# Optimization experiments

Hardware: AMD Instinct MI355X
Metric: run time of the kernel (lower is better)

The kernel has to match this reference:

```python
import math
import jax, jax.numpy as jnp
from jax import lax

D_MODEL = 2048
BATCH = 1
SEQ = 16384
DEPTH = 4
DEC_BATCH = 2
DEC_SEQ = 4096

D_HY = D_MODEL // 4
D_S5 = D_MODEL // 4
D_ML = D_MODEL - D_HY - D_S5
MIX_W = D_HY + D_S5 + D_ML
HY_ORDER = 2
HY_EMB = 33
HY_BANDS = (HY_EMB - 1) // 2
HY_FILT = 64
HY_FAST_DECAY = 0.3
HY_SLOW_DECAY = 1.5
HY_TARGET = 1e-2
S5_GROUP = 16
S5_G = D_S5 // S5_GROUP
S5_P = 64
S5_DT_MIN = 1e-3
S5_DT_MAX = 1e-1
ML_HEADS = 4
ML_DH = D_ML // ML_HEADS
ML_CHUNK = 64
D_FF = 4 * D_MODEL
CONV_W = 3
N_CONV = 3 * D_HY + 2 * D_ML
P_IN = N_CONV + D_S5 + 2 * D_ML + 4 * ML_HEADS
EPS = 1e-6
F32 = jnp.float32


def rms_norm(x, g):
    xf = x.astype(F32)
    y = xf * lax.rsqrt(jnp.mean(xf * xf, axis=-1, keepdims=True) + EPS)
    return (y * g.astype(F32)).astype(x.dtype)


def short_conv(x, w, b):
    L = x.shape[1]
    half = CONV_W // 2
    xp = jnp.pad(x, ((0, 0), (half, CONV_W - 1 - half), (0, 0)))
    out = b
    for j in range(CONV_W):
        out = out + xp[:, j:j + L] * w[j]
    return out


def hyena_filters(L, w1, b1, freq, w2, b2, w3):
    t = jnp.linspace(0.0, 1.0, L, dtype=F32)[:, None]
    w = 2.0 * math.pi * jnp.arange(L, dtype=F32)[:, None] / L
    f = jnp.linspace(1e-4, HY_BANDS - 1, HY_BANDS, dtype=F32)[None, :]
    z = jnp.concatenate([t, jnp.cos(f * w), -jnp.sin(f * w)], axis=-1)
    fr = freq.astype(F32)
    h = jnp.sin(fr * (z @ w1.astype(F32) + b1.astype(F32)))
    h = jnp.sin(fr * (h @ w2.astype(F32) + b2.astype(F32)))
    h = (h @ w3.astype(F32)).reshape(L, HY_ORDER, 2, D_HY)
    deltas = jnp.abs(jnp.linspace(math.log(HY_TARGET) / HY_SLOW_DECAY,
                                  math.log(HY_TARGET) / HY_FAST_DECAY, D_HY, dtype=F32))
    h = h * jnp.exp(-t * deltas)[:, None, None, :]
    fwd = h[:, :, 0]
    bwd = h[1:, :, 1][::-1]
    k = jnp.concatenate([fwd, jnp.zeros((1, HY_ORDER, D_HY), F32), bwd], axis=0)
    k = k * lax.rsqrt(jnp.sum(k * k, axis=0, keepdims=True) + EPS)
    return jnp.fft.rfft(k, axis=0)


def hyena_mixer(hy, kf, skip):
    L = hy.shape[1]
    v, x1, x2 = jnp.split(hy.astype(F32), 3, axis=-1)
    z = v
    for o, gate in enumerate((x1, x2)):
        zf = jnp.fft.rfft(z, n=2 * L, axis=1)
        conv = jnp.fft.irfft(zf * kf[None, :, o], n=2 * L, axis=1)[:, :L]
        z = gate * (conv + skip[o].astype(F32) * z)
    return z


def _lin_combine(e1, e2):
    a1, b1 = e1
    a2, b2 = e2
    return a1 * a2, a2 * b1 + b2


def s5_direction(u, lam_re, lam_im, log_dt, b_re, b_im, c_re, c_im, reverse):
    lam = lax.complex(jnp.minimum(lam_re.astype(F32), -1e-4), lam_im.astype(F32))
    dt = jnp.exp(log_dt.astype(F32))[:, None]
    a_bar = jnp.exp(lam * dt)
    b_bar = ((a_bar - 1.0) / lam)[..., None] * lax.complex(b_re.astype(F32), b_im.astype(F32))
    bu = jnp.einsum('blgh,gph->blgp', u.astype(jnp.complex64), b_bar)
    a = jnp.broadcast_to(a_bar, bu.shape)
    _, xs = lax.associative_scan(_lin_combine, (a, bu), axis=1, reverse=reverse)
    c = lax.complex(c_re.astype(F32), c_im.astype(F32))
    return jnp.real(jnp.einsum('blgp,ghp->blgh', xs, c))


def s5_mixer(u, lam_re, lam_im, log_dt, b_re, b_im, c_re, c_im, d, glu_w, glu_b):
    B_, L, _ = u.shape
    uf = u.astype(F32)
    ug = uf.reshape(B_, L, S5_G, S5_GROUP)
    y = s5_direction(ug, lam_re[0], lam_im[0], log_dt[0], b_re[0], b_im[0], c_re[0], c_im[0], False)
    y = y + s5_direction(ug, lam_re[1], lam_im[1], log_dt[1], b_re[1], b_im[1], c_re[1], c_im[1], True)
    y = y.reshape(B_, L, D_S5) + d.astype(F32) * uf
    g = jax.nn.gelu(y)
    val, gate = jnp.split(g @ glu_w.astype(F32) + glu_b.astype(F32), 2, axis=-1)
    return val * jax.nn.sigmoid(gate)


def mlstm_direction(q, k, v, ig, fg):
    B_, NH, L, DH = q.shape
    nc = L // ML_CHUNK

    def chunks(t):
        return jnp.moveaxis(t.reshape((B_, NH, nc, ML_CHUNK) + t.shape[3:]), 2, 0)

    b = jnp.cumsum(chunks(jax.nn.log_sigmoid(fg)), axis=-1)
    causal = jnp.tril(jnp.ones((ML_CHUNK, ML_CHUNK), dtype=bool))

    def step(carry, inp):
        c, n, m = carry
        qc, kc, vc, ic, bc = inp
        g = bc + m[..., None]
        dmat = bc[..., :, None] - bc[..., None, :] + ic[..., None, :]
        dmat = jnp.where(causal, dmat, -jnp.inf)
        mt = jnp.maximum(g, jnp.max(dmat, axis=-1))
        inter = jnp.exp(g - mt)
        s = jnp.einsum('bhtd,bhsd->bhts', qc, kc) * jnp.exp(dmat - mt[..., None])
        num = inter[..., None] * jnp.einsum('bhtk,bhkv->bhtv', qc, c) + jnp.einsum('bhts,bhsv->bhtv', s, vc)
        den = inter * jnp.einsum('bhtk,bhk->bht', qc, n) + jnp.sum(s, axis=-1)
        h = num / jnp.maximum(jnp.abs(den), jnp.exp(-mt))[..., None]
        b_last = bc[..., -1]
        a = b_last[..., None] - bc + ic
        m_new = jnp.maximum(b_last + m, jnp.max(a, axis=-1))
        decay = jnp.exp(b_last + m - m_new)
        wgt = jnp.exp(a - m_new[..., None])
        c = decay[..., None, None] * c + jnp.einsum('bhtk,bhtv->bhkv', kc * wgt[..., None], vc)
        n = decay[..., None] * n + jnp.einsum('bht,bhtk->bhk', wgt, kc)
        return (c, n, m_new), h

    init = (jnp.zeros((B_, NH, DH, DH), F32), jnp.zeros((B_, NH, DH), F32), jnp.zeros((B_, NH), F32))
    _, h = lax.scan(step, init, (chunks(q), chunks(k), chunks(v), chunks(ig), b))
    return jnp.moveaxis(h, 0, 2).reshape(B_, NH, L, DH)


def mlstm_mixer(qk, v, o, gates, gate_b, norm_g):
    B_, L, _ = v.shape
    qk = jax.nn.silu(qk.astype(F32))

    def heads(t):
        return t.reshape(B_, L, ML_HEADS, ML_DH).transpose(0, 2, 1, 3)

    q = heads(qk[..., :D_ML])
    k = heads(qk[..., D_ML:]) * (ML_DH ** -0.5)
    vv = heads(v.astype(F32))
    g = (gates.astype(F32) + gate_b.astype(F32).reshape(-1)).reshape(B_, L, 4, ML_HEADS).transpose(2, 0, 3, 1)
    h_f = mlstm_direction(q, k, vv, g[0], g[1])
    flip = lambda t: jnp.flip(t, axis=2)
    h_b = flip(mlstm_direction(flip(q), flip(k), flip(vv), flip(g[2]), flip(g[3])))
    h = (h_f + h_b).transpose(0, 2, 1, 3)
    h = rms_norm(h, norm_g.reshape(ML_HEADS, ML_DH)).reshape(B_, L, D_ML)
    return h * jax.nn.sigmoid(o.astype(F32))


def encoder_layer(x, ln_g, w_in, conv_w, conv_b, hy_w1, hy_b1, hy_freq, hy_w2, hy_b2, hy_w3, hy_skip,
                  s5_lam_re, s5_lam_im, s5_log_dt, s5_b_re, s5_b_im, s5_c_re, s5_c_im, s5_d,
                  s5_glu_w, s5_glu_b, ml_gate_b, group_norm, w_out, mlp_w1, mlp_w2):
    L = x.shape[1]
    h = rms_norm(x, ln_g[0])
    proj = h @ w_in
    conv = short_conv(proj[..., :N_CONV], conv_w, conv_b)
    hy_in = conv[..., :3 * D_HY]
    qk = conv[..., 3 * D_HY:]
    s = N_CONV
    u_s5 = proj[..., s:s + D_S5]
    s += D_S5
    v_ml = proj[..., s:s + D_ML]
    s += D_ML
    o_ml = proj[..., s:s + D_ML]
    s += D_ML
    g_ml = proj[..., s:]
    kf = hyena_filters(L, hy_w1, hy_b1, hy_freq, hy_w2, hy_b2, hy_w3)
    y_hy = rms_norm(hyena_mixer(hy_in, kf, hy_skip), group_norm[:D_HY])
    y_s5 = rms_norm(s5_mixer(u_s5, s5_lam_re, s5_lam_im, s5_log_dt, s5_b_re, s5_b_im, s5_c_re, s5_c_im,
                             s5_d, s5_glu_w, s5_glu_b), group_norm[D_HY:D_HY + D_S5])
    y_ml = mlstm_mixer(qk, v_ml, o_ml, g_ml, ml_gate_b, group_norm[D_HY + D_S5:])
    mix = jnp.concatenate([y_hy, y_s5, y_ml], axis=-1).astype(x.dtype) @ w_out
    x = x + rms_norm(mix, ln_g[1])
    h = rms_norm(x, ln_g[2])
    f = jnp.square(jax.nn.relu(h @ mlp_w1)) @ mlp_w2
    return x + rms_norm(f, ln_g[3])


def setup_inputs(seed: int = 0) -> dict:
    key = jax.random.key(seed)
    ks = jax.random.split(key, 32)

    def nrm(k, shape, scale):
        return scale * jax.random.normal(k, shape, F32)

    n_idx = jnp.arange(S5_P, dtype=F32)
    gb = nrm(ks[23], (DEPTH, 4, ML_HEADS), 0.1)
    gb = gb + jnp.array([0.0, 1.0, 0.0, 1.0], F32)[:, None] * jnp.linspace(3.0, 6.0, ML_HEADS, dtype=F32)[None, :]
    return {
        "x_prompt": nrm(ks[0], (BATCH, SEQ, D_MODEL), 1.0),
        "x_sample": nrm(ks[1], (DEC_BATCH, DEC_SEQ, D_MODEL), 1.0),
        "ln_g": 1.0 + nrm(ks[2], (DEPTH, 4, D_MODEL), 0.05),
        "w_in": nrm(ks[3], (DEPTH, D_MODEL, P_IN), D_MODEL ** -0.5),
        "conv_w": nrm(ks[4], (DEPTH, CONV_W, N_CONV), CONV_W ** -0.5),
        "conv_b": nrm(ks[5], (DEPTH, N_CONV), 0.02),
        "hy_w1": nrm(ks[6], (DEPTH, HY_EMB, HY_FILT), HY_EMB ** -0.5),
        "hy_b1": nrm(ks[7], (DEPTH, HY_FILT), 0.1),
        "hy_freq": 1.0 + nrm(ks[8], (DEPTH, HY_FILT), 0.05),
        "hy_w2": nrm(ks[9], (DEPTH, HY_FILT, HY_FILT), HY_FILT ** -0.5),
        "hy_b2": nrm(ks[10], (DEPTH, HY_FILT), 0.1),
        "hy_w3": nrm(ks[11], (DEPTH, HY_FILT, HY_ORDER * 2 * D_HY), HY_FILT ** -0.5),
        "hy_skip": nrm(ks[12], (DEPTH, HY_ORDER, D_HY), 0.3),
        "s5_lam_re": -0.5 + nrm(ks[13], (DEPTH, 2, S5_G, S5_P), 0.01),
# ... rest of the reference not shown
```

## Files before the change

kernel.hip:

```cpp
#include <hip/hip_runtime.h>
#include <hip/hip_cooperative_groups.h>
#include <cstdio>
namespace cg = cooperative_groups;
#ifndef PROBE
#define PROBE 0
#endif
__device__ __forceinline__ int launder_tid() { int t = (int)threadIdx.x; asm volatile("" : "+v"(t)); return t; }
__device__ __forceinline__ int launder_bid() { int t = (int)blockIdx.x; asm volatile("" : "+s"(t)); return t; }
namespace pg8 {
#define PG8_LAS __attribute__((address_space(3)))
typedef unsigned short bf16_t;
typedef short bf16x8 __attribute__((ext_vector_type(8)));
typedef float f32x4 __attribute__((ext_vector_type(4)));
typedef unsigned u32x4 __attribute__((ext_vector_type(4)));
constexpr int BM = 256, BK = 64, HALF = 128, HTB = HALF * BK * 2  , STAGE_BYTES = 8 * HTB, NXCD = 8, WGM = 8;

__host__ __device__ __forceinline__ int lds_byte(int r, int c) { const int st = (r >> 4) * 2 + (c >> 5), rr = r & 15, cc = c & 31, ob = rr * 64 + cc * 2; return st * 1024 + (ob ^ (((ob >> 9) & 1) << 5)); }
__host__ __device__ __forceinline__ void stage_rc(int b, int& R, int& C) { const int st = b / 1024, sb = b % 1024, swz = sb ^ (((sb >> 9) & 1) << 5); R = (st >> 1) * 16 + swz / 64; C = (st & 1) * 32 + (swz % 64) / 2; }
__host__ __device__ __forceinline__ int perm32(int rho) { const int n = rho >> 4, i = rho & 15; return 8 * (i >> 2) + 4 * n + (i & 3); }

struct Unit { int pm, pn; };
struct Gemm { const bf16_t* A; const bf16_t* Bt; int M, N, K; };

struct StaticOrder {
// ... 271 lines not shown
    const int tid = launder_tid();
#pragma unroll
    for (int i = 0; i < 8; ++i) { const int kk = (tid >> 4) + 32 * i, nn4 = (tid & 15) * 4;
        const float4 v = *(const float4*)(src + (size_t)(k0 + kk) * ldsrc + srccol0 + nn4);
        tl[(nn4 + 0) * 257 + kk] = v.x; tl[(nn4 + 1) * 257 + kk] = v.y; tl[(nn4 + 2) * 257 + kk] = v.z; tl[(nn4 + 3) * 257 + kk] = v.w; }
    __syncthreads();
#pragma unroll
    for (int i = 0; i < 4; ++i) { const int item = i * NT + tid, nn = item >> 5, ks = (item & 31) * 8; const float* r = tl + nn * 257 + ks;
      uint4 w; w.x = pk2(r[0], r[1]); w.y = pk2(r[2], r[3]); w.z = pk2(r[4], r[5]); w.w = pk2(r[6], r[7]);
      *(uint4*)(dst + (size_t)(n0 + nn) * K + k0 + ks) = w; }
    __syncthreads();
}
constexpr int CVT_EARLY = 768 + 32 + 256, CVT_ALL = CVT_EARLY + 2048;
__device__ __forceinline__ void convert_tile(const Args& a, int l, int t, float* tl);
constexpr int CVT_WIN = 768;
__device__ void convert_weights(const Args& a, int l, unsigned char* lds) {
    for (int t = launder_bid() + (l == 0 ? 0 : CVT_WIN); t < CVT_EARLY; t += gridDim.x) convert_tile(a, l, t, (float*)lds);
}
__device__ __forceinline__ void convert_tile(const Args& a, int l, int t, float* tl) {
    unsigned char* wb = a.ws + WS_WB;
    const int T0 = 768, T1 = T0 + 32, T2 = T1 + 256, T3 = T2 + 1024;
    {
        if (t < T0) { const int kt = t & 7, ntile = t >> 3; cvt_tile(a.in[3] + (size_t)l * DM * PIN, PIN, kt * 256, ntile * 64, (bf16_t*)(wb + WB_WIN), DM, ntile * 64, tl); }
        else if (t < T1) { const int u = t - T0, kt = u & 1, ntile = u >> 1; const int n0 = ntile * 64, pn = n0 >> 8, bj = (n0 >> 7) & 1, cc = n0 & 127;
            cvt_tile(a.in[21] + (size_t)l * 512 * 1024, 1024, kt * 256, 512 * bj + 128 * pn + cc, (bf16_t*)(wb + WB_GLU), 512, n0, tl); }
        else if (t < T2) { const int u = t - T1, kt = u & 7, ntile = u >> 3; cvt_tile(a.in[25] + (size_t)l * DM * DM, DM, kt * 256, ntile * 64, (bf16_t*)(wb + WB_WOUT), DM, ntile * 64, tl); }
        else if (t < T3) { const int u = t - T2, kt = u & 7, ntile = u >> 3; cvt_tile(a.in[26] + (size_t)l * DM * DFF, DFF, kt * 256, ntile * 64, (bf16_t*)(wb + WB_W1), DM, ntile * 64, tl); }
        else { const int u = t - T3, kt = u & 31, ntile = u >> 5; cvt_tile(a.in[27] + (size_t)l * DFF * DM, DM, kt * 256, ntile * 64, (bf16_t*)(wb + WB_W2), DFF, ntile * 64, tl); }
    }
}

__device__ void h2_phase(const Args& a, int l) {
    const int lane = launder_tid() & 63, wv = launder_tid() >> 6;
    const float* w1 = a.in[6] + (size_t)l * 33 * 64; const float* b1 = a.in[7] + l * 64; const float* fq = a.in[8] + l * 64;
    const float* w2 = a.in[9] + (size_t)l * 64 * 64; const float* b2 = a.in[10] + l * 64;
    float* H2T = (float*)(a.ws + WS_H2T);
    const float frj = fq[lane], b1j = b1[lane], b2j = b2[lane];
    for (int idx = launder_bid() * 8 + wv; idx < 20480; idx += gridDim.x * 8) {
        const int L = idx < 16384 ? 16384 : 4096, n = idx < 16384 ? idx : idx - 16384;
        const float t = (float)n / (float)(L - 1), w = 6.283185307179586f * (float)n / (float)L;
        float zv = 0.f;
        if (lane == 0) zv = t;
        else if (lane <= 32) { const int i = (lane - 1) & 15; const float f = 1e-4f + (float)i * ((15.0f - 1e-4f) / 15.0f); const float ar = f * w; zv = lane <= 16 ? cosf(ar) : -sinf(ar); }
        float pre = b1j;
        for (int k = 0; k < 33; ++k) pre += my_shfl(zv, k) * w1[k * 64 + lane];
        const float h1 = sinf(frj * pre);
        float pre2 = b2j;
        for (int k = 0; k < 64; ++k) pre2 += my_shfl(h1, k) * w2[k * 64 + lane];
        const float h2 = sinf(frj * pre2);
        float* dst = idx < 16384 ? H2T + (size_t)lane * 16384 + n : H2T + (size_t)64 * 16384 + (size_t)lane * 4096 + n;
        *dst = h2;
    }
}

template <int MODE>
__device__ void rows_phase(const Args& a, int l, unsigned char* lds) {
    const int tid = launder_tid(), lane = tid & 63, wv = tid >> 6;
    const bool do_gates = (MODE == 0) || (MODE == 2 && l + 1 < NLAYER);
    const bool do_h = (MODE != 2) || (l + 1 < NLAYER);
    const int ln = (MODE == 2) ? l + 1 : l;
    float* Wg = (float*)lds;
    if (do_gates) {
        const float* wsrc = a.in[3] + (size_t)ln * DM * PIN + NP;
        for (int it = tid; it < 2048 * 4; it += NT) { const int k = it >> 2, j4 = (it & 3) * 4; const float4 v = *(const float4*)(wsrc + (size_t)k * PIN + j4);
            Wg[(j4 + 0) * 2048 + k] = v.x; Wg[(j4 + 1) * 2048 + k] = v.y; Wg[(j4 + 2) * 2048 + k] = v.z; Wg[(j4 + 3) * 2048 + k] = v.w; }
        __syncthreads();
    }
    const float* gA = a.in[2] + (size_t)(l * 4 + (MODE == 1 ? 1 : 3)) * DM;
    const float* gH = a.in[2] + (size_t)(MODE == 1 ? l * 4 + 2 : ln * 4 + 0) * DM;
    const bf16_t* TMPp = (const bf16_t*)(a.ws + WS_TMP);
    bf16_t* H = (bf16_t*)(a.ws + WS_H); float* G = (float*)(a.ws + WS_G);
// ... 25 lines not shown
                uint2 w; w.x = pk2(x[i].x, x[i].y); w.y = pk2(x[i].z, x[i].w); *(uint2*)(hp + i * 256 + lane * 4) = w; }
            if (do_gates) {
                float mine = 0.f;
#pragma unroll 1
                for (int j = 0; j < 16; ++j) { float p = 0.f;
#pragma unroll
                    for (int i = 0; i < 8; ++i) { const float4 wv4 = *(const float4*)(Wg + j * 2048 + i * 256 + lane * 4); p += x[i].x * wv4.x + x[i].y * wv4.y + x[i].z * wv4.z + x[i].w * wv4.w; }
                    p = wave_sum(p); if (lane == j) mine = p; }
                if (lane < 16) G[(size_t)row * 16 + lane] = mine + gb[lane];
            }
        }
    }
    __syncthreads();
}

template <int KIND>
__device__ __forceinline__ void conv_tile(const Args& a, int l, int tt0, int pc0, unsigned char* lds) {
    const int tid = launder_tid();
    const bf16_t* P = (const bf16_t*)(a.ws + WS_P);
    const float* cw = a.in[4] + (size_t)l * 3 * 3584; const float* cb = a.in[5] + (size_t)l * 3584;
    float* tin = (float*)lds;
    float* tout = tin + 66 * 257;
    const bool first = seq_first(tt0), last = seq_last(tt0 + 63);
    for (int it = tid; it < 66 * 32; it += NT) { const int r = it >> 5, sg = it & 31; const int t = tt0 - 1 + r;
        const bool valid = !((r == 0 && first) || (r == 65 && last));
        uint4 w = {0u, 0u, 0u, 0u}; if (valid) w = *(const uint4*)(P + (size_t)t * NP + pc0 + sg * 8);
        float* d = tin + r * 257 + sg * 8; d[0] = bflo(w.x); d[1] = bfhi(w.x); d[2] = bflo(w.y); d[3] = bfhi(w.y); d[4] = bflo(w.z); d[5] = bfhi(w.z); d[6] = bflo(w.w); d[7] = bfhi(w.w); }
    __syncthreads();
    { const int tt = tid & 63, cgp = tid >> 6;
#pragma unroll 4
      for (int e = 0; e < 32; ++e) { const int cc = cgp * 32 + e, c = pc0 + cc; float v;
          if (KIND == 2) v = tin[(tt + 1) * 257 + cc];
          else { v = cb[c] + cw[c] * tin[tt * 257 + cc] + cw[3584 + c] * tin[(tt + 1) * 257 + cc] + cw[2 * 3584 + c] * tin[(tt + 2) * 257 + cc];
              if (KIND == 1) v = v / (1.0f + __expf(-v)) * 0.0625f; }
          tout[cc * 65 + tt] = v; } }
    __syncthreads();
#pragma unroll
    for (int it = 0; it < 4; ++it) { const int cc = (tid >> 3) + 64 * it, ts = (tid & 7) * 8; const float* r = tout + cc * 65 + ts;
      if (KIND == 0) { float* d = (float*)(a.ws + WS_HYIN) + (size_t)(pc0 + cc) * TOK + tt0 + ts; *(float4*)d = make_float4(r[0], r[1], r[2], r[3]); *(float4*)(d + 4) = make_float4(r[4], r[5], r[6], r[7]); }
      else { bf16_t* d = (bf16_t*)(a.ws + (KIND == 1 ? WS_KT : WS_VT)) + (size_t)(pc0 - (KIND == 1 ? 2560 : 4096) + cc) * TOK + tt0 + ts;
          uint4 w; w.x = pk2(r[0], r[1]); w.y = pk2(r[2], r[3]); w.z = pk2(r[4], r[5]); w.w = pk2(r[6], r[7]); *(uint4*)d = w; } }
    if (KIND == 1) {
#pragma unroll
        for (int it = 0; it < 4; ++it) { const int item = it * NT + tid, tt = item >> 5, cs = (item & 31) * 8; const float* r = tout + cs * 65 + tt;
            uint4 w; w.x = pk2(r[0], r[65]); w.y = pk2(r[130], r[195]); w.z = pk2(r[260], r[325]); w.w = pk2(r[390], r[455]);
            *(uint4*)((bf16_t*)(a.ws + WS_QK) + (size_t)(tt0 + tt) * 2048 + (pc0 - 1536) + cs) = w; } }
    __syncthreads();
}
__device__ void conv_phase(const Args& a, int l, unsigned char* lds) {
    const int tid = launder_tid();
    const bf16_t* P = (const bf16_t*)(a.ws + WS_P);
    const float* cw = a.in[4] + (size_t)l * 3 * 3584; const float* cb = a.in[5] + (size_t)l * 3584;
    bf16_t* QK = (bf16_t*)(a.ws + WS_QK);
    for (int u = launder_bid(); u < 384 * 14; u += gridDim.x) {
        const int tt0 = (u / 14) * 64, ct = u % 14;
        if (ct < 6) conv_tile<0>(a, l, tt0, ct * 256, lds);
        else if (ct < 10) conv_tile<1>(a, l, tt0, 2560 + (ct - 6) * 256, lds);
        else conv_tile<2>(a, l, tt0, 4096 + (ct - 10) * 256, lds);
    }
    for (int u = launder_bid(); u < TOK / 32; u += gridDim.x) {
#pragma unroll 1
        for (int it = 0; it < 8; ++it) { const int item = it * NT + tid; const int t = u * 32 + (item >> 7), c8 = (item & 127) * 8; const int c = 1536 + c8;
            const uint4 w1 = *(const uint4*)(P + (size_t)t * NP + c);
            uint4 w0 = {0u, 0u, 0u, 0u}, w2 = {0u, 0u, 0u, 0u};
            if (!seq_first(t)) w0 = *(const uint4*)(P + (size_t)(t - 1) * NP + c);
            if (!seq_last(t)) w2 = *(const uint4*)(P + (size_t)(t + 1) * NP + c);
            const unsigned a0[4] = {w0.x, w0.y, w0.z, w0.w}, a1[4] = {w1.x, w1.y, w1.z, w1.w}, a2[4] = {w2.x, w2.y, w2.z, w2.w};
            float o[8];
#pragma unroll
            for (int e = 0; e < 8; ++e) { const int cc = c + e; const float p0 = (e & 1) ? bfhi(a0[e >> 1]) : bflo(a0[e >> 1]), p1 = (e & 1) ? bfhi(a1[e >> 1]) : bflo(a1[e >> 1]), p2 = (e & 1) ? bfhi(a2[e >> 1]) : bflo(a2[e >> 1]);
                float v = cb[cc] + cw[cc] * p0 + cw[3584 + cc] * p1 + cw[2 * 3584 + cc] * p2; o[e] = v / (1.0f + __expf(-v)); }
            uint4 w; w.x = pk2(o[0], o[1]); w.y = pk2(o[2], o[3]); w.z = pk2(o[4], o[5]); w.w = pk2(o[6], o[7]);
            *(uint4*)(QK + (size_t)t * 2048 + c8) = w; }
    }
}

__device__ void gate_local_phase(const Args& a) {
    const int tid = launder_tid(), lane = tid & 63, wv = tid >> 6;
    const float* G = (const float*)(a.ws + WS_G);
    float* BJ = (float*)(a.ws + WS_BJ); float* PMJ = (float*)(a.ws + WS_PMJ); float* LOC = (float*)(a.ws + WS_LOC); bf16_t* WL = (bf16_t*)(a.ws + WS_WL); float2* BLML = (float2*)(a.ws + WS_BLML);
    for (int wt = launder_bid() * 8 + wv; wt < 8 * 384; wt += gridDim.x * 8) {
        const int dh = wt / 384, gc = wt % 384, dir = dh >> 2, head = dh & 3;
        const int t = dir ? gc * 64 + 63 - lane : gc * 64 + lane;
        const float ig = G[(size_t)t * 16 + dir * 8 + head], fg = G[(size_t)t * 16 + dir * 8 + 4 + head];
        const float lf = fminf(fg, 0.f) - log1pf(__expf(-fabsf(fg)));
        float b = lf;
#pragma unroll
        for (int o = 1; o < 64; o <<= 1) { const float t2 = my_shfl_up(b, o, lane); if (lane >= o) b += t2; }
        float pm = ig - b;
#pragma unroll
        for (int o = 1; o < 64; o <<= 1) { const float t2 = my_shfl_up(pm, o, lane); if (lane >= o) pm = fmaxf(pm, t2); }
        const float blast = my_shfl(b, 63), ml = wave_max(blast - b + ig);
        const size_t o1 = (size_t)dh * TOK + t;
        BJ[o1] = b; PMJ[o1] = pm; LOC[o1] = ig - b; WL[o1] = f2bf(__expf((ig - b) - (ml - blast)));
        if (lane == 0) BLML[dh * 384 + gc] = make_float2(blast, ml);
    }
}
__device__ void sloc_phase(const Args& a) {
    const int tid = launder_tid(), lane = tid & 63, wv = tid >> 6, fr = lane & 15, fq = lane >> 4;
    const bf16_t* QK = (const bf16_t*)(a.ws + WS_QK); bf16_t* SL = (bf16_t*)(a.ws + WS_SL);
    const float* PMJ = (const float*)(a.ws + WS_PMJ); const float* LOC = (const float*)(a.ws + WS_LOC);
    for (int wt = launder_bid() * 8 + wv; wt < 8 * 384 * 4; wt += gridDim.x * 8) {
        const int rt = wt & 3, cg = wt >> 2, dh = cg / 384, gc = cg % 384, dir = dh >> 2, head = dh & 3, nb = gc * 64;
        const int jrow = rt * 16 + fr, tj = dir ? nb + 63 - jrow : nb + jrow;
        bf16x8 qf[8];
        { const bf16_t* qrow = QK + (size_t)tj * 2048 + head * 256 + fq * 8;
#pragma unroll
          for (int kk = 0; kk < 8; ++kk) qf[kk] = *(const bf16x8*)(qrow + kk * 32); }
        float pmr[4];
#pragma unroll
        for (int jj = 0; jj < 4; ++jj) { const int j = rt * 16 + fq * 4 + jj; pmr[jj] = PMJ[(size_t)dh * TOK + (dir ? nb + 63 - j : nb + j)]; }
#pragma unroll
        for (int ct = 0; ct < 4; ++ct) { f32x4 S = (f32x4){0.f, 0.f, 0.f, 0.f};
            const int sn = ct * 16 + fr; const bf16_t* krow = QK + (size_t)(nb + sn) * 2048 + 1024 + head * 256 + fq * 8;
#pragma unroll
            for (int kk = 0; kk < 8; ++kk) { const bf16x8 kf = *(const bf16x8*)(krow + kk * 32); S = __builtin_amdgcn_mfma_f32_16x16x32_bf16(qf[kk], kf, S, 0, 0, 0); }
            const float lc = LOC[(size_t)dh * TOK + nb + sn]; const int sd = dir ? 63 - sn : sn;
#pragma unroll
            for (int jj = 0; jj < 4; ++jj) { const int j = rt * 16 + fq * 4 + jj; const float v = (sd <= j) ? S[jj] * __expf(lc - pmr[jj]) : 0.f;
                SL[((size_t)dh * 384 + gc) * 4096 + j * 64 + sn] = f2bf(v); } }
    }
}

__device__ void hf_phase(const Args& a, int l, unsigned char* lds) {
    const int tid = launder_tid(), lane = tid & 63, wv = tid >> 6, fr = lane & 15, fq = lane >> 4;
    const float* w3 = a.in[11] + (size_t)l * 64 * 2048;
    const float* H2T = (const float*)(a.ws + WS_H2T);
    for (int u = launder_bid(); u < 40 * 32; u += gridDim.x) {
        const int nt = u / 32, col0 = (u % 32) * 64;
        const int L = nt < 32 ? 16384 : 4096, n0 = (nt < 32 ? nt : nt - 32) * 512 + wv * 64;
        const float* hsrc = nt < 32 ? H2T : H2T + (size_t)64 * 16384;
        const int o = col0 >> 10, dir = (col0 >> 9) & 1, cb0 = col0 & 511;
        bf16_t* hf = (bf16_t*)(a.ws + (o ? WS_HF1 : WS_HF0)) + (nt < 32 ? 0 : HF_G1);
        float bw[4][16];
#pragma unroll
        for (int ctile = 0; ctile < 4; ++ctile)
#pragma unroll
            for (int kk = 0; kk < 16; ++kk) bw[ctile][kk] = w3[(size_t)(4 * kk + fq) * 2048 + col0 + ctile * 16 + fr];
#pragma unroll 1
// ... 53 lines not shown
    typedef unsigned u32x4_ __attribute__((ext_vector_type(4)));
    u32x4_ w = {0u, 0u, 0u, 0u};
    if (fq < 2) { const float* ur = us + (bb * 16 + fr) * 16 + fq * 8; const float4 u0 = *(const float4*)ur, u1 = *(const float4*)(ur + 4); w.x = pk2(u0.x, u0.y); w.y = pk2(u0.z, u0.w); w.z = pk2(u1.x, u1.y); w.w = pk2(u1.z, u1.w); }
    const bf16x8 af = __builtin_bit_cast(bf16x8, w);
#pragma unroll
    for (int ct = 0; ct < 8; ++ct) { f32x4 acc = (f32x4){0.f, 0.f, 0.f, 0.f}; acc = __builtin_amdgcn_mfma_f32_16x16x32_bf16(af, q.bm[ct], acc, 0, 0, 0);
#pragma unroll
        for (int jj = 0; jj < 4; ++jj) buf[(fq * 4 + jj) * 132 + ct * 16 + fr] = acc[jj]; }
}
__device__ __forceinline__ void s5_stage_u(const bf16_t* P, int t0, int g, float* us, int lane) {
#pragma unroll
    for (int it = 0; it < 4; ++it) { const int item = it * 64 + lane, tt = item >> 1, hh = (item & 1) * 8;
        const uint4 w = *(const uint4*)(P + (size_t)(t0 + tt) * NP + 3584 + g * 16 + hh);
        float* d = us + tt * 16 + hh; *(float4*)d = make_float4(bflo(w.x), bfhi(w.x), bflo(w.y), bfhi(w.y)); *(float4*)(d + 4) = make_float4(bflo(w.z), bfhi(w.z), bflo(w.w), bfhi(w.w)); }
}
__device__ void s5_l1_phase(const Args& a, int l, unsigned char* lds) {
    const int tid = launder_tid(), lane = tid & 63, wv = tid >> 6, fr = lane & 15, fq = lane >> 4;
    const bf16_t* P = (const bf16_t*)(a.ws + WS_P); float2* FIN = (float2*)(a.ws + WS_FIN);
    float* us = (float*)lds + wv * (S5_SEG * 16 + 16 * 132);
    float* buf = us + S5_SEG * 16;
    for (int bt = launder_bid(); bt < 768; bt += gridDim.x) {
        const int wt = bt * 8 + wv, sg = wt >> 5, g = wt & 31, t0 = sg * S5_SEG;
        __syncthreads();
        s5_stage_u(P, t0, g, us, lane);
        __syncthreads();
#pragma unroll 1
        for (int dir = 0; dir < 2; ++dir) {
            S5Dir q; s5_setup(a, l, dir, g, lane, false, q);
            float xr = 0.f, xi = 0.f;
#pragma unroll 1
            for (int b = 0; b < 8; ++b) { const int bb = dir ? 7 - b : b;
// ... 26 lines not shown
        s5_bu(q, us, buf, bb, fr, fq);
        __syncthreads();
#pragma unroll
        for (int s = 0; s < 16; ++s) { const int s16 = DIR ? 15 - s : s; float2* slot = (float2*)(buf + s16 * 132 + 2 * lane); const float2 bu = *slot;
            const float nr = q.ar * xr - q.ai * xi + bu.x, ni = q.ar * xi + q.ai * xr + bu.y; xr = nr; xi = ni; *slot = make_float2(xr, xi); }
        __syncthreads();
        { const float* xrow = buf + fr * 132 + fq * 32; f32x4 c = acc[bb];
#pragma unroll
          for (int k4 = 0; k4 < 8; ++k4) { const float4 xv = *(const float4*)(xrow + k4 * 4);
              c = __builtin_amdgcn_mfma_f32_16x16x4f32(xv.x, cmf[k4 * 4 + 0], c, 0, 0, 0); c = __builtin_amdgcn_mfma_f32_16x16x4f32(xv.y, cmf[k4 * 4 + 1], c, 0, 0, 0);
              c = __builtin_amdgcn_mfma_f32_16x16x4f32(xv.z, cmf[k4 * 4 + 2], c, 0, 0, 0); c = __builtin_amdgcn_mfma_f32_16x16x4f32(xv.w, cmf[k4 * 4 + 3], c, 0, 0, 0); }
          acc[bb] = c; }
        __syncthreads();
    }
}
__device__ void s5_l3_task(const Args& a, int l, int bt, unsigned char* lds) {
    const int tid = launder_tid(), lane = tid & 63, wv = tid >> 6, fr = lane & 15, fq = lane >> 4;
    const bf16_t* P = (const bf16_t*)(a.ws + WS_P); bf16_t* Y = (bf16_t*)(a.ws + WS_S5Y);
    float* us = (float*)lds + wv * (S5_SEG * 16 + 16 * 132);
    float* buf = us + S5_SEG * 16;
    const int wt = bt * 8 + wv, sg = wt >> 5, g = wt & 31, t0 = sg * S5_SEG;
    const int sfirst = sg < 128 ? 0 : (sg < 160 ? 128 : 160), slast = sg < 128 ? 127 : (sg < 160 ? 159 : 191);
    __syncthreads();
    s5_stage_u(P, t0, g, us, lane);
    __syncthreads();
    f32x4 acc[8];
#pragma unroll
    for (int b = 0; b < 8; ++b) acc[b] = (f32x4){0.f, 0.f, 0.f, 0.f};
    s5_l3_dir<0>(a, l, sg, g, sfirst, slast, us, buf, acc, lane, fr, fq);
    s5_l3_dir<1>(a, l, sg, g, sfirst, slast, us, buf, acc, lane, fr, fq);
    const float dv = a.in[20][l * 512 + g * 16 + fr];
// ... 43 lines not shown
            else { z0 = X[j]; z1 = X[j + q]; z2 = X[j + 2 * q]; z3 = X[j + 3 * q]; }
            const float f4 = (float)k * inv4; const float c4 = cosr(f4), s4 = sinr(f4), c2 = cosr(2.0f * f4), s2 = sinr(2.0f * f4);
            const f32x2 b0 = mul_wc(z1, c2, s2), b1 = mul_wc(z3, c2, s2);
            const f32x2 y0 = z0 + b0, y1 = z0 - b0, y2 = z2 + b1, y3 = z2 - b1;
            const f32x2 g0 = mul_wc(y2, c4, s4);
            const f32x2 g1 = rot_pi(mul_wc(y3, c4, s4));
            const f32x2 x0 = y0 + g0, x2 = y0 - g0, x1 = y1 + g1, x3 = y1 - g1;
            if (q == 1) { *(f32x4*)(X + j) = (f32x4){x0.x, x0.y, x1.x, x1.y}; *(f32x4*)(X + j + 2) = (f32x4){x2.x, x2.y, x3.x, x3.y}; }
            else { X[j] = x0; X[j + q] = x1; X[j + 2 * q] = x2; X[j + 3 * q] = x3; } }
        __syncthreads();
    }
}
__device__ __forceinline__ f32x2 cmul(f32x2 a, f32x2 b) { return (f32x2){a.x * b.x - a.y * b.y, a.x * b.y + a.y * b.x}; }
__device__ __forceinline__ f32x2 cconj(f32x2 a) { return (f32x2){a.x, -a.y}; }
template <int L, int NSEQ>
__device__ void hyena_task(const Args& a, int l, int c, unsigned char* lds) {
    constexpr int HP = L / 2 / NT;
    constexpr int LOGN = (L == 16384) ? 14 : 12;
    const int tid = launder_tid();
    f32x2* X = (f32x2*)lds;
    float* red = (float*)(lds + 131072);
    f32x2* SCR = (f32x2*)(a.ws + WS_SCR) + (size_t)launder_bid() * 16384;
    float* HYIN = (float*)(a.ws + WS_HYIN);
    const int tok0 = (L == 16384) ? 0 : 16384;
    f32x2 y[NSEQ][HP];
    float* zrow = HYIN + (size_t)c * TOK + tok0;
    __syncthreads();
#pragma unroll 1
    for (int o = 0; o < 2; ++o) {
        const bf16_t* hfw = (const bf16_t*)(a.ws + (o ? WS_HF1 : WS_HF0)) + (L == 16384 ? 0 : HF_G1) + (size_t)c * L;
        const bf16_t* hbw = (const bf16_t*)(a.ws + (o ? WS_HF1 : WS_HF0)) + (L == 16384 ? 0 : HF_G1) + (size_t)(512 + c) * L;
// ... 147 lines not shown
#pragma unroll
        for (int di = 0; di < 4; ++di) { f32x4 cacc = CT[vt][di] * decay;
            cacc = __builtin_amdgcn_mfma_f32_16x16x32_bf16(s.kf[di][0], vt < ML_NVT ? vf[vt < ML_NVT ? vt : 0][0] : an[0], cacc, 0, 0, 0); cacc = __builtin_amdgcn_mfma_f32_16x16x32_bf16(s.kf[di][1], vt < ML_NVT ? vf[vt < ML_NVT ? vt : 0][1] : an[1], cacc, 0, 0, 0);
            CT[vt][di] = cacc; }
    __builtin_amdgcn_sched_barrier(0);
    if (c + 2 < nchunk) ml_load_upd(x, s, c + 2);
    __builtin_amdgcn_sched_barrier(0);
#pragma unroll
    for (int vt = 0; vt < ML_NVT + 1; ++vt)
#pragma unroll
        for (int di = 0; di < 4; ++di)
            { uint2 w_; w_.x = pk2(CT[vt][di][0], CT[vt][di][1]); w_.y = pk2(CT[vt][di][2], CT[vt][di][3]); *(uint2*)(CTn + (vt * 16 + x.fr) * 264 + (x.rw * 4 + di) * 16 + x.fq * 4) = w_; }
    m = mnew;
    ML_BAR();
}
__device__ void mlstm_task(const Args& a, int task, unsigned char* lds) {
    const int tid = launder_tid(), lane = tid & 63, wv = tid >> 6;
    int seq, rem; if (task < 8 * ML_NVS) { seq = 0; rem = task; } else { seq = 1 + (task - 8 * ML_NVS) / (8 * ML_NVS); rem = (task - 8 * ML_NVS) % (8 * ML_NVS); }
    MlCtx x;
    x.vs = rem % ML_NVS; x.dir = (rem / ML_NVS) & 1; x.head = rem / (2 * ML_NVS); x.dh = x.dir * 4 + x.head; x.lane = lane; x.fr = lane & 15; x.fq = lane >> 4; x.rw = wv & 3;
    x.L = seq == 0 ? 16384 : 4096; x.tok0 = seq == 0 ? 0 : 16384 + (seq - 1) * 4096; const int nchunk = x.L / 64;
    x.QK = (const bf16_t*)(a.ws + WS_QK); x.SL = (const bf16_t*)(a.ws + WS_SL);
    x.KT = (const bf16_t*)(a.ws + WS_KT) + (size_t)x.head * 256 * TOK; x.VT = (const bf16_t*)(a.ws + WS_VT) + (size_t)(x.head * 256 + x.vs * ML_VB) * TOK;
    x.BJ = (const float*)(a.ws + WS_BJ) + (size_t)x.dh * TOK; x.PMJ = (const float*)(a.ws + WS_PMJ) + (size_t)x.dh * TOK; x.WL = (const bf16_t*)(a.ws + WS_WL) + (size_t)x.dh * TOK;
    x.BLML = (const float2*)(a.ws + WS_BLML) + x.dh * 384;
    x.MLH = (bf16_t*)(a.ws + WS_MLH) + (size_t)x.dir * TOK * 1024;
    x.VST = (bf16_t*)(lds + 2 * ML_ROWS * 264 * 2);
    x.CTb0 = (bf16_t*)lds;
    __syncthreads();
    for (int i = tid; i < ML_ROWS * 264; i += NT) x.CTb0[i] = 0;
    __syncthreads();
// ... 8 lines not shown
        f32x4 CT[ML_NVT + 1][4];
#pragma unroll
        for (int i = 0; i < ML_NVT + 1; ++i)
#pragma unroll
            for (int j = 0; j < 4; ++j) CT[i][j] = (f32x4){0.f, 0.f, 0.f, 0.f};
        MlUpdSet s0, s1;
        ml_load_upd(x, s0, 0); ml_load_upd(x, s1, 1);
        ML_BAR();
#pragma unroll 1
        for (int c = 0; c < nchunk; c += 4) { ml_upd_step(x, s0, CT, c, nchunk, m); ml_upd_step(x, s1, CT, c + 1, nchunk, m); ml_upd_step(x, s0, CT, c + 2, nchunk, m); ml_upd_step(x, s1, CT, c + 3, nchunk, m); }
    }
    __syncthreads();
}
#undef ML_BAR

__device__ void groupnorm_phase(const Args& a, int l, unsigned char* lds) {
    const int tid = launder_tid(), tt = tid >> 4, sub = tid & 15;
    const float* gn = a.in[24] + (size_t)l * 2048;
    const float* HYIN = (const float*)(a.ws + WS_HYIN); const float* S5O = (const float*)(a.ws + WS_S5O); const bf16_t* MLH = (const bf16_t*)(a.ws + WS_MLH);
    const bf16_t* P = (const bf16_t*)(a.ws + WS_P); bf16_t* MIX = (bf16_t*)(a.ws + WS_MIX);
    float* hy = (float*)lds;
    for (int u = launder_bid(); u < TOK / 32; u += gridDim.x) {
        const int t0 = u * 32, t = t0 + tt;
        __syncthreads();
#pragma unroll
        for (int it = 0; it < 8; ++it) { const int c = (tid >> 3) + 64 * it, sg = (tid & 7) * 4; const float4 v = *(const float4*)(HYIN + (size_t)c * TOK + t0 + sg);
            float* d = hy + c * 33 + sg; d[0] = v.x; d[1] = v.y; d[2] = v.z; d[3] = v.w; }
        __syncthreads();
        { float ss = 0.f;
#pragma unroll
          for (int i = 0; i < 32; ++i) { const float v = hy[(sub + 16 * i) * 33 + tt]; ss += v * v; }
// ... 23 lines not shown
            for (int e = 0; e < 16; ++e) ss += hv[e] * hv[e];
            ss += shflx(ss, 1, tid & 63); ss += shflx(ss, 2, tid & 63); ss += shflx(ss, 4, tid & 63); ss += shflx(ss, 8, tid & 63);
            const float rs = rsqrtf(ss * (1.0f / 256.0f) + EPSN);
#pragma unroll
            for (int i = 0; i < 2; ++i) { const int c0 = hd * 256 + sub * 8 + 128 * i; const uint4 wo = *(const uint4*)(P + (size_t)t * NP + 5120 + c0);
                const float og[8] = {bflo(wo.x), bfhi(wo.x), bflo(wo.y), bfhi(wo.y), bflo(wo.z), bfhi(wo.z), bflo(wo.w), bfhi(wo.w)}; float o[8];
#pragma unroll
                for (int e = 0; e < 8; ++e) o[e] = hv[i * 8 + e] * rs * gn[1024 + c0 + e] * sigmoidf_(og[e]);
                uint4 w; w.x = pk2(o[0], o[1]); w.y = pk2(o[2], o[3]); w.z = pk2(o[4], o[5]); w.w = pk2(o[6], o[7]);
                *(uint4*)(MIX + (size_t)t * 2048 + 1024 + c0) = w; } }
    }
    __syncthreads();
}

constexpr int NTASK_ML = 24 * ML_NVS, NTASK_HY0 = 512, NTASK_HY1 = 512, NTASK_S5 = 768, NTASK_CV = CVT_ALL - CVT_EARLY, NTASK_MIX = NTASK_ML + NTASK_HY0 + NTASK_HY1 + NTASK_S5, NTASK_D = NTASK_MIX + NTASK_CV + CVT_WIN;
__device__ void mixers_phase(const Args& a, int l, unsigned char* lds, int coff, int mask = 15) {
    unsigned* ctr = (unsigned*)(a.ws + WS_CTR) + l * 64 + coff;
    volatile int* slot = (volatile int*)(lds + LDS_BYTES - 64);
    for (;;) {
        __syncthreads();
        if (launder_tid() == 0) *slot = (int)atomicAdd(ctr, 1u);
        __syncthreads();
        int task = *slot;
        if (task >= NTASK_D + (PROBE == 21 ? NTASK_S5 : 0)) break;
        if (PROBE == 21 && task >= NTASK_D) task -= NTASK_S5 + NTASK_CV + CVT_WIN;
        const int cls = task < NTASK_ML ? 1 : (task < NTASK_ML + NTASK_HY0 + NTASK_HY1 ? 2 : (task < NTASK_MIX ? 4 : 8));
        if (!(mask & cls)) continue;
        if (task < NTASK_ML) mlstm_task(a, task, lds);
        else if (task < NTASK_ML + NTASK_HY0) hyena_task<16384, 1>(a, l, task - NTASK_ML, lds);
        else if (task < NTASK_ML + NTASK_HY0 + NTASK_HY1) hyena_task<4096, 2>(a, l, task - NTASK_ML - NTASK_HY0, lds);
        else if (task < NTASK_MIX) s5_l3_task(a, l, task - (NTASK_ML + NTASK_HY0 + NTASK_HY1), lds);
// ... 192 lines not shown
```

Baseline: 16.30 ms.

## Software-pipeline conv tile loads through registers and force-inline phase functions

Restructures the short-conv phase so the next tile's global loads are prefetched into registers while the current tile is computed. Input tiles are now staged in LDS as bf16 instead of fp32, and each thread slides a three-tap window along time, keeping a fixed channel and reading one new row per step. Nearly all phase functions are also marked force-inline to remove call overhead. The cost is higher register pressure in the single persistent kernel, which could reduce occupancy or cause spills.

```diff
diff --git a/kernel.hip b/kernel.hip
--- a/kernel.hip
+++ b/kernel.hip
@@ -309,7 +309,7 @@
 constexpr int CVT_EARLY = 768 + 32 + 256, CVT_ALL = CVT_EARLY + 2048;
 __device__ __forceinline__ void convert_tile(const Args& a, int l, int t, float* tl);
 constexpr int CVT_WIN = 768;
-__device__ void convert_weights(const Args& a, int l, unsigned char* lds) {
+__device__ __forceinline__ void convert_weights(const Args& a, int l, unsigned char* lds) {
     for (int t = launder_bid() + (l == 0 ? 0 : CVT_WIN); t < CVT_EARLY; t += gridDim.x) convert_tile(a, l, t, (float*)lds);
 }
 __device__ __forceinline__ void convert_tile(const Args& a, int l, int t, float* tl) {
@@ -325,7 +325,7 @@
     }
 }
 
-__device__ void h2_phase(const Args& a, int l) {
+__device__ __forceinline__ void h2_phase(const Args& a, int l) {
     const int lane = launder_tid() & 63, wv = launder_tid() >> 6;
     const float* w1 = a.in[6] + (size_t)l * 33 * 64; const float* b1 = a.in[7] + l * 64; const float* fq = a.in[8] + l * 64;
     const float* w2 = a.in[9] + (size_t)l * 64 * 64; const float* b2 = a.in[10] + l * 64;
@@ -349,7 +349,7 @@
 }
 
 template <int MODE>
-__device__ void rows_phase(const Args& a, int l, unsigned char* lds) {
+__device__ __forceinline__ void rows_phase(const Args& a, int l, unsigned char* lds) {
     const int tid = launder_tid(), lane = tid & 63, wv = tid >> 6;
     const bool do_gates = (MODE == 0) || (MODE == 2 && l + 1 < NLAYER);
     const bool do_h = (MODE != 2) || (l + 1 < NLAYER);
@@ -405,27 +405,37 @@
     __syncthreads();
 }
 
+__device__ __forceinline__ void conv_decode(int u, int& tt0, int& pc0, int& kind) {
+    tt0 = (u / 14) * 64; const int ct = u % 14;
+    if (ct < 6) { kind = 0; pc0 = ct * 256; } else if (ct < 10) { kind = 1; pc0 = 2560 + (ct - 6) * 256; } else { kind = 2; pc0 = 4096 + (ct - 10) * 256; }
+}
+__device__ __forceinline__ void conv_load(const bf16_t* P, int tt0, int pc0, int tid, uint4 (&w)[5]) {
+    const bool first = seq_first(tt0), last = seq_last(tt0 + 63);
+#pragma unroll
+    for (int i = 0; i < 5; ++i) { const int it = tid + i * NT; w[i] = (uint4){0u, 0u, 0u, 0u};
+        if (it < 66 * 32) { const int r = it >> 5, sg = it & 31; const bool valid = !((r == 0 && first) || (r == 65 && last));
+            if (valid) w[i] = *(const uint4*)(P + (size_t)(tt0 - 1 + r) * NP + pc0 + sg * 8); } }
+}
+__device__ __forceinline__ void conv_stage(bf16_t* tin, int tid, const uint4 (&w)[5]) {
+#pragma unroll
+    for (int i = 0; i < 5; ++i) { const int it = tid + i * NT;
+        if (it < 66 * 32) { const int r = it >> 5, sg = it & 31; *(uint4*)(tin + r * 264 + sg * 8) = w[i]; } }
+}
 template <int KIND>
-__device__ __forceinline__ void conv_tile(const Args& a, int l, int tt0, int pc0, unsigned char* lds) {
-    const int tid = launder_tid();
-    const bf16_t* P = (const bf16_t*)(a.ws + WS_P);
+__device__ __forceinline__ void conv_compute(const Args& a, int l, int pc0, int tid, const bf16_t* tin, float* tout) {
     const float* cw = a.in[4] + (size_t)l * 3 * 3584; const float* cb = a.in[5] + (size_t)l * 3584;
-    float* tin = (float*)lds;
-    float* tout = tin + 66 * 257;
-    const bool first = seq_first(tt0), last = seq_last(tt0 + 63);
-    for (int it = tid; it < 66 * 32; it += NT) { const int r = it >> 5, sg = it & 31; const int t = tt0 - 1 + r;
-        const bool valid = !((r == 0 && first) || (r == 65 && last));
-        uint4 w = {0u, 0u, 0u, 0u}; if (valid) w = *(const uint4*)(P + (size_t)t * NP + pc0 + sg * 8);
-        float* d = tin + r * 257 + sg * 8; d[0] = bflo(w.x); d[1] = bfhi(w.x); d[2] = bflo(w.y); d[3] = bfhi(w.y); d[4] = bflo(w.z); d[5] = bfhi(w.z); d[6] = bflo(w.w); d[7] = bfhi(w.w); }
-    __syncthreads();
-    { const int tt = tid & 63, cgp = tid >> 6;
-#pragma unroll 4
-      for (int e = 0; e < 32; ++e) { const int cc = cgp * 32 + e, c = pc0 + cc; float v;
-          if (KIND == 2) v = tin[(tt + 1) * 257 + cc];
-          else { v = cb[c] + cw[c] * tin[tt * 257 + cc] + cw[3584 + c] * tin[(tt + 1) * 257 + cc] + cw[2 * 3584 + c] * tin[(tt + 2) * 257 + cc];
-              if (KIND == 1) v = v / (1.0f + __expf(-v)) * 0.0625f; }
-          tout[cc * 65 + tt] = v; } }
-    __syncthreads();
+    const int cc = tid & 255, t0 = (tid >> 8) * 32, c = pc0 + cc;
+    float w0 = 0.f, w1 = 0.f, w2 = 0.f, bias = 0.f;
+    if (KIND != 2) { bias = cb[c]; w0 = cw[c]; w1 = cw[3584 + c]; w2 = cw[2 * 3584 + c]; }
+    float pv = bf2f(tin[t0 * 264 + cc]), cv = bf2f(tin[(t0 + 1) * 264 + cc]);
+#pragma unroll 8
+    for (int e = 0; e < 32; ++e) { const int tt = t0 + e; const float nv = bf2f(tin[(tt + 2) * 264 + cc]); float v;
+        if (KIND == 2) v = cv;
+        else { v = bias + w0 * pv + w1 * cv + w2 * nv; if (KIND == 1) v = v / (1.0f + __expf(-v)) * 0.0625f; }
+        tout[cc * 65 + tt] = v; pv = cv; cv = nv; }
+}
+template <int KIND>
+__device__ __forceinline__ void conv_store(const Args& a, int tt0, int pc0, int tid, const float* tout) {
 #pragma unroll
     for (int it = 0; it < 4; ++it) { const int cc = (tid >> 3) + 64 * it, ts = (tid & 7) * 8; const float* r = tout + cc * 65 + ts;
       if (KIND == 0) { float* d = (float*)(a.ws + WS_HYIN) + (size_t)(pc0 + cc) * TOK + tt0 + ts; *(float4*)d = make_float4(r[0], r[1], r[2], r[3]); *(float4*)(d + 4) = make_float4(r[4], r[5], r[6], r[7]); }
@@ -436,18 +446,27 @@
         for (int it = 0; it < 4; ++it) { const int item = it * NT + tid, tt = item >> 5, cs = (item & 31) * 8; const float* r = tout + cs * 65 + tt;
             uint4 w; w.x = pk2(r[0], r[65]); w.y = pk2(r[130], r[195]); w.z = pk2(r[260], r[325]); w.w = pk2(r[390], r[455]);
             *(uint4*)((bf16_t*)(a.ws + WS_QK) + (size_t)(tt0 + tt) * 2048 + (pc0 - 1536) + cs) = w; } }
-    __syncthreads();
-}
-__device__ void conv_phase(const Args& a, int l, unsigned char* lds) {
+}
+__device__ __forceinline__ void conv_phase(const Args& a, int l, unsigned char* lds) {
     const int tid = launder_tid();
     const bf16_t* P = (const bf16_t*)(a.ws + WS_P);
     const float* cw = a.in[4] + (size_t)l * 3 * 3584; const float* cb = a.in[5] + (size_t)l * 3584;
     bf16_t* QK = (bf16_t*)(a.ws + WS_QK);
-    for (int u = launder_bid(); u < 384 * 14; u += gridDim.x) {
-        const int tt0 = (u / 14) * 64, ct = u % 14;
-        if (ct < 6) conv_tile<0>(a, l, tt0, ct * 256, lds);
-        else if (ct < 10) conv_tile<1>(a, l, tt0, 2560 + (ct - 6) * 256, lds);
-        else conv_tile<2>(a, l, tt0, 4096 + (ct - 10) * 256, lds);
+    bf16_t* tin = (bf16_t*)lds;
+    float* tout = (float*)(lds + 66 * 264 * 2);
+    constexpr int NTILE = 384 * 14;
+    const int G = (int)gridDim.x;
+    uint4 wreg[5];
+    { const int u0 = launder_bid(); if (u0 < NTILE) { int tt0, pc0, kind; conv_decode(u0, tt0, pc0, kind); conv_load(P, tt0, pc0, tid, wreg); } }
+    for (int u = launder_bid(); u < NTILE; u += G) {
+        int tt0, pc0, kind; conv_decode(u, tt0, pc0, kind);
+        conv_stage(tin, tid, wreg);
+        __syncthreads();
+        if (u + G < NTILE) { int tn, pn, kn; conv_decode(u + G, tn, pn, kn); conv_load(P, tn, pn, tid, wreg); }
+        if (kind == 0) conv_compute<0>(a, l, pc0, tid, tin, tout); else if (kind == 1) conv_compute<1>(a, l, pc0, tid, tin, tout); else conv_compute<2>(a, l, pc0, tid, tin, tout);
+        __syncthreads();
+        if (kind == 0) conv_store<0>(a, tt0, pc0, tid, tout); else if (kind == 1) conv_store<1>(a, tt0, pc0, tid, tout); else conv_store<2>(a, tt0, pc0, tid, tout);
+        __syncthreads();
     }
     for (int u = launder_bid(); u < TOK / 32; u += gridDim.x) {
 #pragma unroll 1
@@ -466,7 +485,7 @@
     }
 }
 
-__device__ void gate_local_phase(const Args& a) {
+__device__ __forceinline__ void gate_local_phase(const Args& a) {
     const int tid = launder_tid(), lane = tid & 63, wv = tid >> 6;
     const float* G = (const float*)(a.ws + WS_G);
     float* BJ = (float*)(a.ws + WS_BJ); float* PMJ = (float*)(a.ws + WS_PMJ); float* LOC = (float*)(a.ws + WS_LOC); bf16_t* WL = (bf16_t*)(a.ws + WS_WL); float2* BLML = (float2*)(a.ws + WS_BLML);
@@ -487,7 +506,7 @@
         if (lane == 0) BLML[dh * 384 + gc] = make_float2(blast, ml);
     }
 }
-__device__ void sloc_phase(const Args& a) {
+__device__ __forceinline__ void sloc_phase(const Args& a) {
     const int tid = launder_tid(), lane = tid & 63, wv = tid >> 6, fr = lane & 15, fq = lane >> 4;
     const bf16_t* QK = (const bf16_t*)(a.ws + WS_QK); bf16_t* SL = (bf16_t*)(a.ws + WS_SL);
     const float* PMJ = (const float*)(a.ws + WS_PMJ); const float* LOC = (const float*)(a.ws + WS_LOC);
@@ -513,7 +532,7 @@
     }
 }
 
-__device__ void hf_phase(const Args& a, int l, unsigned char* lds) {
+__device__ __forceinline__ void hf_phase(const Args& a, int l, unsigned char* lds) {
     const int tid = launder_tid(), lane = tid & 63, wv = tid >> 6, fr = lane & 15, fq = lane >> 4;
     const float* w3 = a.in[11] + (size_t)l * 64 * 2048;
     const float* H2T = (const float*)(a.ws + WS_H2T);
@@ -597,7 +616,7 @@
         const uint4 w = *(const uint4*)(P + (size_t)(t0 + tt) * NP + 3584 + g * 16 + hh);
         float* d = us + tt * 16 + hh; *(float4*)d = make_float4(bflo(w.x), bfhi(w.x), bflo(w.y), bfhi(w.y)); *(float4*)(d + 4) = make_float4(bflo(w.z), bfhi(w.z), bflo(w.w), bfhi(w.w)); }
 }
-__device__ void s5_l1_phase(const Args& a, int l, unsigned char* lds) {
+__device__ __forceinline__ void s5_l1_phase(const Args& a, int l, unsigned char* lds) {
     const int tid = launder_tid(), lane = tid & 63, wv = tid >> 6, fr = lane & 15, fq = lane >> 4;
     const bf16_t* P = (const bf16_t*)(a.ws + WS_P); float2* FIN = (float2*)(a.ws + WS_FIN);
     float* us = (float*)lds + wv * (S5_SEG * 16 + 16 * 132);
@@ -654,7 +673,7 @@
         __syncthreads();
     }
 }
-__device__ void s5_l3_task(const Args& a, int l, int bt, unsigned char* lds) {
+__device__ __forceinline__ void s5_l3_task(const Args& a, int l, int bt, unsigned char* lds) {
     const int tid = launder_tid(), lane = tid & 63, wv = tid >> 6, fr = lane & 15, fq = lane >> 4;
     const bf16_t* P = (const bf16_t*)(a.ws + WS_P); bf16_t* Y = (bf16_t*)(a.ws + WS_S5Y);
     float* us = (float*)lds + wv * (S5_SEG * 16 + 16 * 132);
@@ -728,7 +747,7 @@
 __device__ __forceinline__ f32x2 cmul(f32x2 a, f32x2 b) { return (f32x2){a.x * b.x - a.y * b.y, a.x * b.y + a.y * b.x}; }
 __device__ __forceinline__ f32x2 cconj(f32x2 a) { return (f32x2){a.x, -a.y}; }
 template <int L, int NSEQ>
-__device__ void hyena_task(const Args& a, int l, int c, unsigned char* lds) {
+__device__ __forceinline__ void hyena_task(const Args& a, int l, int c, unsigned char* lds) {
     constexpr int HP = L / 2 / NT;
     constexpr int LOGN = (L == 16384) ? 14 : 12;
     const int tid = launder_tid();
@@ -906,7 +925,7 @@
     m = mnew;
     ML_BAR();
 }
-__device__ void mlstm_task(const Args& a, int task, unsigned char* lds) {
+__device__ __forceinline__ void mlstm_task(const Args& a, int task, unsigned char* lds) {
     const int tid = launder_tid(), lane = tid & 63, wv = tid >> 6;
     int seq, rem; if (task < 8 * ML_NVS) { seq = 0; rem = task; } else { seq = 1 + (task - 8 * ML_NVS) / (8 * ML_NVS); rem = (task - 8 * ML_NVS) % (8 * ML_NVS); }
     MlCtx x;
@@ -945,7 +964,7 @@
 }
 #undef ML_BAR
 
-__device__ void groupnorm_phase(const Args& a, int l, unsigned char* lds) {
+__device__ __forceinline__ void groupnorm_phase(const Args& a, int l, unsigned char* lds) {
     const int tid = launder_tid(), tt = tid >> 4, sub = tid & 15;
     const float* gn = a.in[24] + (size_t)l * 2048;
     const float* HYIN = (const float*)(a.ws + WS_HYIN); const float* S5O = (const float*)(a.ws + WS_S5O); const bf16_t* MLH = (const bf16_t*)(a.ws + WS_MLH);
@@ -999,7 +1018,7 @@
 }
 
 constexpr int NTASK_ML = 24 * ML_NVS, NTASK_HY0 = 512, NTASK_HY1 = 512, NTASK_S5 = 768, NTASK_CV = CVT_ALL - CVT_EARLY, NTASK_MIX = NTASK_ML + NTASK_HY0 + NTASK_HY1 + NTASK_S5, NTASK_D = NTASK_MIX + NTASK_CV + CVT_WIN;
-__device__ void mixers_phase(const Args& a, int l, unsigned char* lds, int coff, int mask = 15) {
+__device__ __forceinline__ void mixers_phase(const Args& a, int l, unsigned char* lds, int coff, int mask = 15) {
     unsigned* ctr = (unsigned*)(a.ws + WS_CTR) + l * 64 + coff;
     volatile int* slot = (volatile int*)(lds + LDS_BYTES - 64);
     for (;;) {
```

Result: no change. 16.02 ms (-1.7%).
